# Optimization experiments

Hardware: AMD Instinct MI355X
Metric: run time of the kernel (lower is better)

Reference implementation:

```python
import jax, jax.numpy as jnp
from jax import lax
import numpy as np

D_MODEL = 1024
BATCH = 4
SEQ = 4096
DEPTH = 1
DEC_BATCH = 32
DEC_SEQ = 32
PAST_LEN = 2048

CHUNK = 64
GDN_HEADS = 4
GDN_DK = 128
GDN_DV = 128
GDN_CONV = 4
ATT_HEADS = 8
ATT_DH = 64
BAND_CHUNKS = 8
WINDOW = BAND_CHUNKS * CHUNK
MAX_REL = 128
D_FF = 2816
FFN_CONV = 3
EPS = 1e-6

GDN_QKV = GDN_HEADS * (2 * GDN_DK + GDN_DV)
GDN_Z = GDN_HEADS * GDN_DV
ATT_W = ATT_HEADS * ATT_DH
MIX_WIDTH = GDN_HEADS * GDN_DV + ATT_W
IN_COLS = GDN_QKV + GDN_Z + 2 * GDN_HEADS + 3 * ATT_W


def rmsnorm(x, w):
    xf = x.astype(jnp.float32)
    y = xf * lax.rsqrt(jnp.mean(xf * xf, axis=-1, keepdims=True) + EPS)
    return (y * w.astype(jnp.float32)).astype(x.dtype)


def l2norm(x):
    xf = x.astype(jnp.float32)
    return xf * lax.rsqrt(jnp.sum(xf * xf, axis=-1, keepdims=True) + EPS)


def causal_dwconv(x, prev, w):
    width = w.shape[0]
    t = x.shape[1]
    xp = jnp.concatenate([prev.astype(x.dtype), x], axis=1)
    out = sum(xp[:, i:i + t] * w[i].astype(x.dtype) for i in range(width))
    return out, xp[:, xp.shape[1] - (width - 1):]


def gated_delta_chunked(q, k, v, g, beta, s0, chunk):
    B, T, H, DK = q.shape
    DV = v.shape[-1]
    N = T // chunk
    f32 = jnp.float32

    def blocks(a):
        a = a.astype(f32).reshape((B, N, chunk) + a.shape[2:])
        return jnp.moveaxis(a, (1, 3), (0, 2))

    q = blocks(q) * (DK ** -0.5)
    k = blocks(k)
    v = blocks(v)
    g = blocks(g)
    beta = blocks(beta)
    G = jnp.cumsum(g, axis=-1)
    incl = jnp.tril(jnp.ones((chunk, chunk), bool))
    strict = jnp.tril(jnp.ones((chunk, chunk), bool), k=-1)
    diff = G[..., :, None] - G[..., None, :]
    gam = jnp.where(incl, jnp.exp(jnp.where(incl, diff, 0.0)), 0.0)
    kb = k * beta[..., None]
    a_mat = jnp.where(strict, jnp.einsum('nbhid,nbhjd->nbhij', kb, k) * gam, 0.0)
    eye = jnp.eye(chunk, dtype=f32)
    rhs = jnp.concatenate([v * beta[..., None], kb * jnp.exp(G)[..., None]], axis=-1)
    sol = lax.linalg.triangular_solve(eye + a_mat, rhs, left_side=True, lower=True, unit_diagonal=True)
    u_blk, w_blk = sol[..., :DV], sol[..., DV:]
    qk = jnp.where(incl, jnp.einsum('nbhid,nbhjd->nbhij', q, k) * gam, 0.0)
    qg = q * jnp.exp(G)[..., None]
    kg = k * jnp.exp(G[..., -1:] - G)[..., None]
    decay_last = jnp.exp(G[..., -1])

    def step(S, xs):
        qg_c, kg_c, u_c, w_c, qk_c, dl = xs
        v_new = u_c - jnp.einsum('bhck,bhkv->bhcv', w_c, S)
        o = jnp.einsum('bhck,bhkv->bhcv', qg_c, S) + jnp.einsum('bhij,bhjv->bhiv', qk_c, v_new)
        S = S * dl[..., None, None] + jnp.einsum('bhck,bhcv->bhkv', kg_c, v_new)
        return S, o

    S, o = lax.scan(step, s0.astype(f32), (qg, kg, u_blk, w_blk, qk, decay_last))
    o = jnp.moveaxis(o, (0, 2), (1, 3)).reshape(B, T, H, DV)
    return o, S


def gated_deltanet(qkv, z, b_raw, a_raw, conv_prev, s0, conv_w, a_log, dt_bias, norm_w, chunk):
    B, T, _ = qkv.shape
    qkv, conv_state = causal_dwconv(qkv, conv_prev, conv_w)
    qkv = jax.nn.silu(qkv)
    q, k, v = jnp.split(qkv, [GDN_HEADS * GDN_DK, 2 * GDN_HEADS * GDN_DK], axis=-1)
    q = l2norm(q.reshape(B, T, GDN_HEADS, GDN_DK))
    k = l2norm(k.reshape(B, T, GDN_HEADS, GDN_DK))
    v = v.reshape(B, T, GDN_HEADS, GDN_DV)
    beta = jax.nn.sigmoid(b_raw.astype(jnp.float32))
    g = -jnp.exp(a_log.astype(jnp.float32)) * jax.nn.softplus(a_raw.astype(jnp.float32) + dt_bias.astype(jnp.float32))
    o, S = gated_delta_chunked(q, k, v, g, beta, s0, chunk)
    o = rmsnorm(o.astype(qkv.dtype), norm_w) * jax.nn.silu(z.reshape(B, T, GDN_HEADS, GDN_DV))
    return o.reshape(B, T, GDN_Z), S.astype(s0.dtype), conv_state


def rel_bias_lookup(table, rel):
    idx = jnp.clip(rel, -MAX_REL, MAX_REL) + MAX_REL
    return table[:, idx].astype(jnp.float32)


def band_attention_prompt(q, k, v, table):
    B, T, H, DH = q.shape
    N = T // CHUNK
    nb = BAND_CHUNKS + 1
    qc = q.reshape(B, N, CHUNK, H, DH)
    pad = jnp.zeros((B, WINDOW, H, DH), k.dtype)
    kc = jnp.concatenate([pad, k], axis=1).reshape(B, N + BAND_CHUNKS, CHUNK, H, DH)
    vc = jnp.concatenate([pad, v], axis=1).reshape(B, N + BAND_CHUNKS, CHUNK, H, DH)
    kband = jnp.concatenate([kc[:, m:m + N] for m in range(nb)], axis=2)
    vband = jnp.concatenate([vc[:, m:m + N] for m in range(nb)], axis=2)
    s = jnp.einsum('bnqhd,bnkhd->bnhqk', qc, kband).astype(jnp.float32) * (DH ** -0.5)
    rel = WINDOW + jnp.arange(CHUNK)[:, None] - jnp.arange(nb * CHUNK)[None, :]
    s = s + rel_bias_lookup(table, rel)[None, None]
    key_pos = (jnp.arange(N)[:, None] - BAND_CHUNKS) * CHUNK + jnp.arange(nb * CHUNK)[None, :]
    s = jnp.where((key_pos >= 0)[None, :, None, None, :], s, -jnp.inf)
    p = jax.nn.softmax(s, axis=-1).astype(v.dtype)
    o = jnp.einsum('bnhqk,bnkhd->bnqhd', p, vband)
    return o.reshape(B, T, H, DH)


def band_attention_sample(q, k_new, v_new, k_cache, v_cache, table):
    T = q.shape[1]
    lc = k_cache.shape[1]
    kk = jnp.concatenate([k_cache.astype(k_new.dtype), k_new], axis=1)
    vv = jnp.concatenate([v_cache.astype(v_new.dtype), v_new], axis=1)
    s = jnp.einsum('bqhd,bkhd->bhqk', q, kk).astype(jnp.float32) * (ATT_DH ** -0.5)
    rel = lc + jnp.arange(T)[:, None] - jnp.arange(lc + T)[None, :]
    s = s + rel_bias_lookup(table, rel)[None]
    p = jax.nn.softmax(s, axis=-1).astype(vv.dtype)
    return jnp.einsum('bhqk,bkhd->bqhd', p, vv)


def hybrid_layer(x, band_cache, s0, qkv_prev, ffn_prev, gdn_chunk, lw):
    (norm_mix_pre, w_in, qkv_conv_w, a_log, dt_bias, gdn_norm_w, rel_bias,
     attn_norm_w, w_out, norm_mix_post, norm_ffn_pre, w_gate_up, ffn_conv_w,
     ffn_conv_b, w_down, norm_ffn_post) = lw
    B, T, _ = x.shape
    u = rmsnorm(x, norm_mix_pre)
    p = u @ w_in
    c0 = GDN_QKV
    c1 = c0 + GDN_Z
    c2 = c1 + GDN_HEADS
    c3 = c2 + GDN_HEADS
    c4 = c3 + ATT_W
    c5 = c4 + ATT_W
    qkv_a, z_a, b_a, a_a, q_b, k_b, v_b = jnp.split(p, [c0, c1, c2, c3, c4, c5], axis=-1)
    o_a, s_new, qkv_state = gated_deltanet(qkv_a, z_a, b_a, a_a, qkv_prev, s0, qkv_conv_w,
                                           a_log, dt_bias, gdn_norm_w, gdn_chunk)
    q_b = q_b.reshape(B, T, ATT_HEADS, ATT_DH)
    k_b = k_b.reshape(B, T, ATT_HEADS, ATT_DH)
    v_b = v_b.reshape(B, T, ATT_HEADS, ATT_DH)
    if band_cache is None:
        o_b = band_attention_prompt(q_b, k_b, v_b, rel_bias)
        keep = min(WINDOW, T)
        k_rows, v_rows = k_b[:, T - keep:], v_b[:, T - keep:]
    else:
        o_b = band_attention_sample(q_b, k_b, v_b, band_cache[0], band_cache[1], rel_bias)
        k_rows, v_rows = k_b, v_b
    o_b = rmsnorm(o_b, attn_norm_w).reshape(B, T, ATT_W)
    mix = jnp.concatenate([o_a, o_b], axis=-1) @ w_out
    x = x + rmsnorm(mix, norm_mix_post)
    u = rmsnorm(x, norm_ffn_pre)
    gate, up = jnp.split(u @ w_gate_up, 2, axis=-1)
    gate, ffn_state = causal_dwconv(gate, ffn_prev, ffn_conv_w)
    h = jax.nn.gelu(gate + ffn_conv_b.astype(gate.dtype), approximate=True) * up
    x = x + rmsnorm(h @ w_down, norm_ffn_post)
    return x, k_rows, v_rows, s_new, qkv_state, ffn_state


def setup_inputs(seed: int = 0) -> dict:
    key = jax.random.key(seed)
    ks = jax.random.split(key, 32)
    f32 = jnp.float32
    lc = min(WINDOW, PAST_LEN)

    def nrm(k, shape, scale):
        return jax.random.normal(k, shape, f32) * scale

    def gain(k, n):
        return 1.0 + 0.01 * jax.random.normal(k, (DEPTH, n), f32)

    dt = jnp.exp(jax.random.uniform(ks[9], (DEPTH, GDN_HEADS), f32, np.log(0.001), np.log(0.1)))
    return {
        'x_prompt': nrm(ks[0], (BATCH, SEQ, D_MODEL), 1.0),
        'x_sample': nrm(ks[1], (DEC_BATCH, DEC_SEQ, D_MODEL), 1.0),
        'cache_band_k': nrm(ks[2], (DEPTH, DEC_BATCH, lc, ATT_HEADS, ATT_DH), 1.0),
        'cache_band_v': nrm(ks[3], (DEPTH, DEC_BATCH, lc, ATT_HEADS, ATT_DH), 1.0),
        'state_delta': nrm(ks[4], (DEPTH, DEC_BATCH, GDN_HEADS, GDN_DK, GDN_DV), 0.1),
        'state_qkv_conv': nrm(ks[5], (DEPTH, DEC_BATCH, GDN_CONV - 1, GDN_QKV), 1.0),
        'state_ffn_conv': nrm(ks[6], (DEPTH, DEC_BATCH, FFN_CONV - 1, D_FF), 1.0),
        'norm_mix_pre': gain(ks[7], D_MODEL),
        'w_in': nrm(ks[8], (DEPTH, D_MODEL, IN_COLS), D_MODEL ** -0.5),
        'qkv_conv_w': nrm(ks[10], (DEPTH, GDN_CONV, GDN_QKV), GDN_CONV ** -0.5),
        'a_log': jnp.log(jax.random.uniform(ks[11], (DEPTH, GDN_HEADS), f32, 1.0, 16.0)),
        'dt_bias': dt + jnp.log(-jnp.expm1(-dt)),
        'gdn_norm_w': gain(ks[12], GDN_DV),
        'rel_bias': nrm(ks[13], (DEPTH, ATT_HEADS, 2 * MAX_REL + 1), 0.1),
        'attn_norm_w': gain(ks[14], ATT_DH),
        'w_out': nrm(ks[15], (DEPTH, MIX_WIDTH, D_MODEL), MIX_WIDTH ** -0.5),
        'norm_mix_post': gain(ks[16], D_MODEL),
        'norm_ffn_pre': gain(ks[17], D_MODEL),
        'w_gate_up': nrm(ks[18], (DEPTH, D_MODEL, 2 * D_FF), D_MODEL ** -0.5),
        'ffn_conv_w': nrm(ks[19], (DEPTH, FFN_CONV, D_FF), FFN_CONV ** -0.5),
        'ffn_conv_b': nrm(ks[20], (DEPTH, D_FF), 0.01),
        'w_down': nrm(ks[21], (DEPTH, D_FF, D_MODEL), D_FF ** -0.5),
        'norm_ffn_post': gain(ks[22], D_MODEL),
    }


def _stack(outs, i):
    return jnp.stack([o[i] for o in outs], axis=0)


def reference(x_prompt, x_sample, cache_band_k, cache_band_v, state_delta, state_qkv_conv,
              state_ffn_conv, norm_mix_pre, w_in, qkv_conv_w, a_log, dt_bias, gdn_norm_w,
              rel_bias, attn_norm_w, w_out, norm_mix_post, norm_ffn_pre, w_gate_up,
              ffn_conv_w, ffn_conv_b, w_down, norm_ffn_post):
    weights = (norm_mix_pre, w_in, qkv_conv_w, a_log, dt_bias, gdn_norm_w, rel_bias,
               attn_norm_w, w_out, norm_mix_post, norm_ffn_pre, w_gate_up, ffn_conv_w,
               ffn_conv_b, w_down, norm_ffn_post)
    xp, xs = x_prompt, x_sample
    bp = xp.shape[0]
    outs_p, outs_s = [], []
    for l in range(DEPTH):
        lw = tuple(w[l] for w in weights)
        s0_p = jnp.zeros((bp, GDN_HEADS, GDN_DK, GDN_DV), xp.dtype)
        qkv0_p = jnp.zeros((bp, GDN_CONV - 1, GDN_QKV), xp.dtype)
        ffn0_p = jnp.zeros((bp, FFN_CONV - 1, D_FF), xp.dtype)
        xp, kp, vp, sp, cqp, cfp = hybrid_layer(xp, None, s0_p, qkv0_p, ffn0_p, CHUNK, lw)
        xs, ksm, vsm, ssm, cqs, cfs = hybrid_layer(
            xs, (cache_band_k[l], cache_band_v[l]), state_delta[l], state_qkv_conv[l],
            state_ffn_conv[l], xs.shape[1], lw)
        outs_p.append((kp, vp, sp, cqp, cfp))
        outs_s.append((ksm, vsm, ssm, cqs, cfs))
# ... rest of the reference not shown
```

## Files before the change

### kernel.hip

```cpp
#include <hip/hip_runtime.h>
#include <cstdio>
#include <cstdint>
namespace pg8 {
#define PG8_LAS __attribute__((address_space(3)))
typedef unsigned short bf16_t;
typedef short bf16x8 __attribute__((ext_vector_type(8)));
typedef float f32x4 __attribute__((ext_vector_type(4)));
typedef unsigned u32x4 __attribute__((ext_vector_type(4)));
constexpr int BM = 256, BK = 64, HALF = 128, HTB = HALF * BK * 2  , STAGE_BYTES = 8 * HTB, NXCD = 8, WGM = 8;

__host__ __device__ __forceinline__ int lds_byte(int r, int c) { const int st = (r >> 4) * 2 + (c >> 5), rr = r & 15, cc = c & 31, ob = rr * 64 + cc * 2; return st * 1024 + (ob ^ (((ob >> 9) & 1) << 5)); }
__host__ __device__ __forceinline__ void stage_rc(int b, int& R, int& C) { const int st = b / 1024, sb = b % 1024, swz = sb ^ (((sb >> 9) & 1) << 5); R = (st >> 1) * 16 + swz / 64; C = (st & 1) * 32 + (swz % 64) / 2; }
__host__ __device__ __forceinline__ int perm32(int rho) { const int n = rho >> 4, i = rho & 15; return 8 * (i >> 2) + 4 * n + (i & 3); }

struct Unit { int pm, pn, kq; };
struct Gemm { const bf16_t* A; const bf16_t* Bt; int M, N, K, ld; };

struct StaticOrder {
    int nM, nN, nwg, G, c;
    __host__ __device__ void init(int M, int N, int G_, int c_) { nM = M / BM; nN = N / BM; nwg = nM * nN; G = G_; c = c_; }
    __host__ __device__ bool next(int i, Unit& u) const {
        const long L = (long)i * G + c; if (L >= nwg) return false;
        int wgid = (int)L; { const int q = nwg / NXCD, r = nwg % NXCD, xcd = wgid % NXCD, off = wgid / NXCD; wgid = (xcd < r ? xcd * (q + 1) : r * (q + 1) + (xcd - r) * q) + off; }
        const int nig = WGM * nN, gid = wgid / nig, fm = gid * WGM, gsz = (nM - fm) < WGM ? (nM - fm) : WGM;
// ... 322 lines not shown
__device__ __forceinline__ void phase_prologue(LAS unsigned char* lds, const float* xp, const float* xs, const float* nw, const float* w_in, const float* w_out, const float* w_gu, const float* w_dn,
                                               unsigned char* ws, int vcu, int G, int tid, int lane, int wave) {
    LAS float* scr = (LAS float*)(lds + wave * 8448);
    LAS float* W8T = (LAS float*)(lds + 67584);
    for (int k = tid; k < 1024; k += 512) {
        const f32x4 a = *(const f32x4*)(w_in + (size_t)k * INC + 2048), b = *(const f32x4*)(w_in + (size_t)k * INC + 2052);
        W8T[0 * 1024 + k] = a.x; W8T[1 * 1024 + k] = a.y; W8T[2 * 1024 + k] = a.z; W8T[3 * 1024 + k] = a.w;
        W8T[4 * 1024 + k] = b.x; W8T[5 * 1024 + k] = b.y; W8T[6 * 1024 + k] = b.z; W8T[7 * 1024 + k] = b.w;
    }
    __syncthreads();
    const int gw = vcu * NWAVES + wave, NGW = G * NWAVES;
    bf16* Win_t = (bf16*)(ws + WS_WIN); bf16* Wout_t = (bf16*)(ws + WS_WOUT); bf16* Wgu_t = (bf16*)(ws + WS_WGU); bf16* Wdn_t = (bf16*)(ws + WS_WDN);
    constexpr int I_A = 16 * 64, I_B = 16 * 48, I_O = 16 * 32, I_GU = 16 * 176, I_DN = 44 * 32;
    constexpr int NITEMS = I_A + I_B + I_O + I_GU + I_DN;
    for (int it = gw; it < NITEMS; it += NGW) {
        int r = it;
        if (r < I_A) { p0_transpose_item(w_in, INC, D, 2048, Win_t, 0, scr, r, lane); continue; } r -= I_A;
        if (r < I_B) { p0_transpose_item(w_in + 2056, INC, D, 1536, Win_t, 2048, scr, r, lane); continue; } r -= I_B;
        if (r < I_O) { p0_transpose_item(w_out, D, D, D, Wout_t, 0, scr, r, lane); continue; } r -= I_O;
        if (r < I_GU) { p0_transpose_item(w_gu, 2 * FF, D, 2 * FF, Wgu_t, 0, scr, r, lane); continue; } r -= I_GU;
        p0_transpose_item(w_dn, D, FF, D, Wdn_t, 0, scr, r, lane);
    }
    bf16* U = (bf16*)(ws + WS_U); float* AB = (float*)(ws + WS_AB);
    for (int m = gw; m < M; m += NGW) {
        const float* xrow = m < MP ? xp + (size_t)m * D : xs + (size_t)(m - MP) * D;
        f32x4 v[4]; float s = 0.f;
#pragma unroll
        for (int j = 0; j < 4; ++j) { v[j] = ((const f32x4*)xrow)[lane + 64 * j]; s += (v[j].x * v[j].x + v[j].y * v[j].y) + (v[j].z * v[j].z + v[j].w * v[j].w); }
        const float rstd = rsq_(wave_sum(s) * (1.f / D) + EPS);
        unsigned long long* o8 = (unsigned long long*)(U + (size_t)m * D) + lane;
#pragma unroll
        for (int j = 0; j < 4; ++j) { const f32x4 g = ((const f32x4*)nw)[lane + 64 * j]; v[j] = v[j] * rstd * g;
            o8[64 * j] = (unsigned long long)pk2(v[j].x, v[j].y) | ((unsigned long long)pk2(v[j].z, v[j].w) << 32); }
        float dv = 0.f;
#pragma unroll
        for (int jj = 0; jj < 8; ++jj) { float acc = 0.f;
#pragma unroll
            for (int j = 0; j < 4; ++j) { const f32x4 w = *(const LAS f32x4*)(W8T + jj * 1024 + 4 * lane + 256 * j); acc += (v[j].x * w.x + v[j].y * w.y) + (v[j].z * w.z + v[j].w * w.w); }
            acc = wave_sum(acc); if (lane == jj) dv = acc; }
        if (lane < 8) AB[(size_t)m * 8 + lane] = dv;
    }
}

__device__ __forceinline__ void phase_copy_outputs(const bf16* P, float* out, int gtid, int nth) {
    for (int e = gtid; e < 4 * 512 * 512; e += nth) { const int b = e >> 18, j = (e >> 9) & 511, c = e & 511; const size_t row = (size_t)(b * SEQ + 3584 + j) * NIN;
        out[O_BKP + e] = bf1(P[row + PC_KB + c]); out[O_BVP + e] = bf1(P[row + PC_VB + c]); }
    for (int e = gtid; e < 32 * 32 * 512; e += nth) { const int r = e >> 9, c = e & 511; const size_t row = (size_t)(MP + r) * NIN;
        out[O_BKS + e] = bf1(P[row + PC_KB + c]); out[O_BVS + e] = bf1(P[row + PC_VB + c]); }
    for (int e = gtid; e < 4 * 3 * 1536; e += nth) { const int b = e / 4608, i = (e / 1536) % 3, c = e % 1536; out[O_QCP + e] = bf1(P[(size_t)(b * SEQ + 4093 + i) * NIN + c]); }
    for (int e = gtid; e < 32 * 3 * 1536; e += nth) { const int b = e / 4608, i = (e / 1536) % 3, c = e % 1536; out[O_QCS + e] = bf1(P[(size_t)(MP + b * 32 + 29 + i) * NIN + c]); }
}

__device__ __forceinline__ bf16x8 pack8(const f32x4& a, const f32x4& b) { const v4u t = {pk2(a[0], a[1]), pk2(a[2], a[3]), pk2(b[0], b[1]), pk2(b[2], b[3])}; return __builtin_bit_cast(bf16x8, t); }
__device__ __forceinline__ int kperm(int k) { const int kk = k & 31; return (k & ~31) | (8 * ((kk & 15) >> 2) + (kk & 3) + 4 * (kk >> 4)); }
__device__ __forceinline__ void gdn_pre_unit(LAS unsigned char* lds, int u, const bf16* P, const float* AB, const float* st_qkv, const float* conv_w, const float* a_log, const float* dt_bias,
                                             bf16* gmain, bf16* gqk, bf16* gs, float* DL, int tid, int lane, int wave) {
    LAS float* RHS = (LAS float*)(lds + 0);
    LAS bf16* QB = (LAS bf16*)(lds + 65536);
    LAS bf16* KB = (LAS bf16*)(lds + 82944);
    LAS bf16* RAW = (LAS bf16*)(lds + 100352);
    LAS bf16* KGT = (LAS bf16*)(lds + 117760);
    LAS bf16* AMN = (LAS bf16*)(lds + 117760);
    LAS float* TD = (LAS float*)(lds + 117760 + 10240);
    LAS bf16* TB = (LAS bf16*)(lds + 117760 + 14336);
    LAS float* SMG = (LAS float*)(lds + 136192);
    const bool prompt = u < 1024;
    int b, h, n, m0, valid; bf16 *o_w, *o_qg, *o_kgt, *o_ut, *o_qk;
    if (prompt) { b = u >> 8; h = (u >> 6) & 3; n = u & 63; m0 = b * SEQ + n * 64; valid = 64; bf16* base = gmain + (size_t)u * 32768; o_w = base; o_qg = base + 8192; o_kgt = base + 16384; o_ut = base + 24576; o_qk = gqk + (size_t)u * 4096; }
    else { const int su = u - 1024; b = su >> 2; h = su & 3; n = 0; m0 = MP + b * 32; valid = 32; bf16* base = gs + (size_t)su * 36864; o_w = base; o_qg = base + 8192; o_kgt = base + 16384; o_ut = base + 24576; o_qk = base + 32768; }
    if (wave == 0) {
        const int i = lane; const bool v = i < valid;
        const float araw = v ? AB[(size_t)(m0 + i) * 8 + 4 + h] : 0.f, braw = v ? AB[(size_t)(m0 + i) * 8 + h] : 0.f;
        const float A = expf(a_log[h]); const float x = araw + dt_bias[h];
        const float sp = x > 20.f ? x : log1pf(expf(x));
        const float g = v ? -A * sp : 0.f; const float beta = v ? 1.f / (1.f + expf(-braw)) : 0.f;
        float Gc = g;
#pragma unroll
        for (int off = 1; off < 64; off <<= 1) { const float t = __shfl_up(Gc, off); if (lane >= off) Gc += t; }
        const float Gl = __shfl(Gc, 63);
        SMG[i] = Gc; SMG[64 + i] = beta; SMG[128 + i] = expf(Gc); SMG[192 + i] = expf(Gl - Gc);
        if (lane == 0) DL[u] = expf(Gl);
    }
    __syncthreads();
#pragma unroll 1
    for (int part = 0; part < 3; ++part) {
        const int pcol = (part == 0 ? 512 : part == 1 ? 0 : 1024) + h * 128;
#pragma unroll
        for (int pass = 0; pass < 3; ++pass) {
            const int rr = (tid >> 4) + 32 * pass, ch = tid & 15;
            if (rr < 67) {
                v4u val = {0u, 0u, 0u, 0u};
                if (prompt) { const int ts = n * 64 - 3 + rr; if (ts >= 0) val = *(const v4u*)(P + (size_t)(b * SEQ + ts) * NIN + pcol + ch * 8); }
                else { if (rr < 3) { const float* s = st_qkv + ((size_t)b * 3 + rr) * 1536 + pcol + ch * 8; const f32x4 a = *(const f32x4*)s, c = *(const f32x4*)(s + 4); val = (v4u){pk2(a.x, a.y), pk2(a.z, a.w), pk2(c.x, c.y), pk2(c.z, c.w)}; }
                       else if (rr - 3 < 32) val = *(const v4u*)(P + (size_t)(MP + b * 32 + rr - 3) * NIN + pcol + ch * 8); }
                *(LAS v4u*)(RAW + rr * 128 + ch * 8) = val;
            }
        }
        __syncthreads();
        float w0[4], w1[4];
#pragma unroll
        for (int i = 0; i < 4; ++i) { const f32x2 t = *(const f32x2*)(conv_w + i * 1536 + pcol + 2 * lane); w0[i] = t.x; w1[i] = t.y; }
#pragma unroll 2
        for (int rq = 0; rq < 8; ++rq) {
            const int r = wave * 8 + rq;
            float y0 = 0.f, y1 = 0.f;
#pragma unroll
            for (int i = 0; i < 4; ++i) { const unsigned xw = *(const LAS unsigned*)(RAW + (r + i) * 128 + 2 * lane); y0 += w0[i] * bflo(xw); y1 += w1[i] * bfhi(xw); }
            float s0 = y0 * sigmoidf_(y0), s1 = y1 * sigmoidf_(y1);
            if (r >= valid) { s0 = 0.f; s1 = 0.f; }
            if (part == 2) { const float be = SMG[64 + r]; *(LAS f32x2*)(RHS + r * 256 + 2 * lane) = (f32x2){s0 * be, s1 * be}; }
            else {
                const float rinv = rsq_(wave_sum(s0 * s0 + s1 * s1) + EPS);
                if (part == 0) { const float k0 = s0 * rinv, k1 = s1 * rinv; *(LAS unsigned*)(KB + r * 136 + 2 * lane) = pk2(k0, k1);
                    const float be = SMG[64 + r] * SMG[128 + r]; *(LAS f32x2*)(RHS + r * 256 + 128 + 2 * lane) = (f32x2){k0 * be, k1 * be};
                    const float egl = SMG[192 + r]; KGT[(2 * lane) * 64 + kperm(r)] = f2bf(k0 * egl); KGT[(2 * lane + 1) * 64 + kperm(r)] = f2bf(k1 * egl); }
                else { const float sc = rinv * 0.08838834764831845f; const float q0 = s0 * sc, q1 = s1 * sc; *(LAS unsigned*)(QB + r * 136 + 2 * lane) = pk2(q0, q1);
                    const float eg = SMG[128 + r]; *(unsigned*)(o_qg + r * 128 + kperm(2 * lane)) = pk2(q0 * eg, q1 * eg); }
            }
        }
        __syncthreads();
        if (part == 0) {
#pragma unroll
            for (int k = 0; k < 2; ++k) { const int pi = tid + 512 * k; *(v4u*)(o_kgt + pi * 8) = *(const LAS v4u*)(KGT + pi * 8); }
        }
    }
    {
        const int mat = wave >> 2, ti = (wave >> 1) & 1, tj = wave & 1, r32 = lane & 31, hi = lane >> 5;
        const LAS bf16* Ab = (mat == 0 ? KB : QB) + (32 * ti + r32) * 136 + 8 * hi;
        const LAS bf16* Bb = KB + (32 * tj + r32) * 136 + 8 * hi;
        f32x16 acc;
#pragma unroll
        for (int r = 0; r < 16; ++r) acc[r] = 0.f;
#pragma unroll
        for (int s = 0; s < 8; ++s) acc = MFMA32(*(const LAS bf16x8*)(Ab + 16 * s), *(const LAS bf16x8*)(Bb + 16 * s), acc);
        const int j = 32 * tj + r32; const float Gj = SMG[j];
#pragma unroll
        for (int r = 0; r < 16; ++r) { const int i = 32 * ti + crow(r, hi); const float dec = expf(fminf(SMG[i] - Gj, 0.f));
            if (mat == 0) { const float av = (i > j) ? acc[r] * SMG[64 + i] * dec : 0.f; AMN[i * 80 + kperm(j)] = f2bf(-av); if ((i >> 4) == (j >> 4)) TD[(i >> 4) * 256 + (i & 15) * 16 + (j & 15)] = av; }
            else o_qk[i * 64 + kperm(j)] = f2bf((i >= j) ? acc[r] * dec : 0.f); }
    }
    __syncthreads();
    if (wave == 0) {
        const int bb = lane >> 4, c = lane & 15; float y[16];
        const LAS float* tdp = TD + bb * 256;
#pragma unroll
        for (int i = 0; i < 16; ++i) { float a[16];
#pragma unroll
            for (int j4 = 0; j4 < 4; ++j4) if (4 * j4 < i) { const f32x4 t = *(const LAS f32x4*)(tdp + i * 16 + 4 * j4); a[4 * j4] = t.x; a[4 * j4 + 1] = t.y; a[4 * j4 + 2] = t.z; a[4 * j4 + 3] = t.w; }
            float s0 = (i == c) ? 1.f : 0.f, s1 = 0.f;
#pragma unroll
            for (int j = 0; j < i; ++j) { if (j & 1) s1 = fmaf(-a[j], y[j], s1); else s0 = fmaf(-a[j], y[j], s0); }
            y[i] = s0 + s1;
            const int pc = 8 * (c >> 2) + (c & 3);
            TB[(bb * 16 + i) * 32 + pc] = f2bf(y[i]); TB[(bb * 16 + i) * 32 + pc + 4] = 0; }
    }
    __syncthreads();
    {
        const int cl = lane & 15, q = lane >> 4;
        const f32x4 zero4 = {0.f, 0.f, 0.f, 0.f};
        const LAS unsigned char* amn = (const LAS unsigned char*)AMN + cl * 160 + q * 16;
        const LAS unsigned char* tbp = (const LAS unsigned char*)TB + cl * 64 + q * 16;
#pragma unroll 1
        for (int nt = 0; nt < 2; ++nt) {
            const int col = 32 * wave + 16 * nt + cl;
            f32x4 X[4];
#pragma unroll
            for (int b4 = 0; b4 < 4; ++b4) {
                f32x4 R;
#pragma unroll
                for (int r = 0; r < 4; ++r) R[r] = RHS[(16 * b4 + 4 * q + r) * 256 + col];
                if (b4 == 1) R = MFMA16(*(const LAS bf16x8*)(amn + 16 * 160), pack8(X[0], zero4), R);
                if (b4 == 2) R = MFMA16(*(const LAS bf16x8*)(amn + 32 * 160), pack8(X[0], X[1]), R);
                if (b4 == 3) { R = MFMA16(*(const LAS bf16x8*)(amn + 48 * 160), pack8(X[0], X[1]), R); R = MFMA16(*(const LAS bf16x8*)(amn + 48 * 160 + 64), pack8(X[2], zero4), R); }
                X[b4] = MFMA16(*(const LAS bf16x8*)(tbp + b4 * 16 * 64), pack8(R, zero4), zero4);
            }
            if (wave < 4) {
#pragma unroll
                for (int b4 = 0; b4 < 4; ++b4) *(v2u*)(o_ut + col * 64 + 16 * b4 + 4 * q) = (v2u){pk2(X[b4][0], X[b4][1]), pk2(X[b4][2], X[b4][3])};
            } else { const int pk = kperm(col - 128);
#pragma unroll
                for (int b4 = 0; b4 < 4; ++b4)
#pragma unroll
                    for (int r = 0; r < 4; ++r) o_w[(16 * b4 + 4 * q + r) * 128 + pk] = f2bf(X[b4][r]); }
        }
    }
    __syncthreads();
}

constexpr int SB_W = 0, SB_QG = 18432, SB_KGT = 36864, SB_QK = 57344, SB_UT = 67584, SB_SIZE = 76800;
__device__ __forceinline__ bf16x8 ldfrag(const LAS unsigned char* p) { return *(const LAS bf16x8*)p; }
// ... 28 lines not shown
#undef LD_LOAD
#undef LD_WRITE
    } else {
        const int cl = lane & 15, q = lane >> 4, cw = wave, c0 = 64 * half + 16 * cw;
        f32x4 S[8];
#pragma unroll
        for (int mt = 0; mt < 8; ++mt)
#pragma unroll
            for (int r = 0; r < 4; ++r) S[mt][r] = S0 ? S0[(16 * mt + 4 * q + r) * 128 + c0 + cl] : 0.f;
        const unsigned laneoff = (unsigned)q * (4u * D * 2u) + (unsigned)(c0 + cl) * 2u;
        dumpoff += (unsigned)lane * 2u;
        const int dlbits = (int)__float_as_uint(lane < nsteps ? DLp[lane] : 1.f);
#define SCAN_STEP(n, buf) do { \
        SCAN_BAR();                                            \
        if (prog && tid == 0) __hip_atomic_store(prog, (unsigned)(n) + 1u, RLX_AGENT); \
        const LAS unsigned char* bb_ = lds + (buf) * SB_SIZE; \
        const float dl_ = __uint_as_float(__builtin_amdgcn_readlane(dlbits, (n))); \
        bf16x8 Sb_[4]; \
        _Pragma("unroll") for (int ks = 0; ks < 4; ++ks) Sb_[ks] = pack8(S[2 * ks], S[2 * ks + 1]); \
        f32x4 vn_[4], o_[4]; \
        _Pragma("unroll") for (int mt = 0; mt < 4; ++mt) { \
            f32x4 aw_ = {0.f, 0.f, 0.f, 0.f}, ao_ = {0.f, 0.f, 0.f, 0.f}; \
            const LAS unsigned char* wp_ = bb_ + SB_W + (16 * mt + cl) * 288 + q * 16; const LAS unsigned char* qp_ = bb_ + SB_QG + (16 * mt + cl) * 288 + q * 16; \
            _Pragma("unroll") for (int ks = 0; ks < 4; ++ks) { aw_ = MFMA16(ldfrag(wp_ + ks * 64), Sb_[ks], aw_); ao_ = MFMA16(ldfrag(qp_ + ks * 64), Sb_[ks], ao_); } \
            const v2u uu_ = *(const LAS v2u*)(bb_ + SB_UT + (16 * cw + cl) * 144 + (16 * mt + 4 * q) * 2); \
            vn_[mt] = (f32x4){bflo(uu_.x) - aw_[0], bfhi(uu_.x) - aw_[1], bflo(uu_.y) - aw_[2], bfhi(uu_.y) - aw_[3]}; \
            o_[mt] = ao_; } \
        bf16x8 Vb_[2]; \
        _Pragma("unroll") for (int ks = 0; ks < 2; ++ks) Vb_[ks] = pack8(vn_[2 * ks], vn_[2 * ks + 1]); \
        _Pragma("unroll") for (int mt = 0; mt < 4; ++mt) { const LAS unsigned char* kp_ = bb_ + SB_QK + (16 * mt + cl) * 160 + q * 16; \
            _Pragma("unroll") for (int ks = 0; ks < 2; ++ks) o_[mt] = MFMA16(ldfrag(kp_ + ks * 64), Vb_[ks], o_[mt]); } \
        _Pragma("unroll") for (int mt = 0; mt < 8; ++mt) { S[mt] = S[mt] * dl_; const LAS unsigned char* kp_ = bb_ + SB_KGT + (16 * mt + cl) * 160 + q * 16; \
            _Pragma("unroll") for (int ks = 0; ks < 2; ++ks) S[mt] = MFMA16(ldfrag(kp_ + ks * 64), Vb_[ks], S[mt]); } \
        _Pragma("unroll") for (int mt = 0; mt < 4; ++mt) _Pragma("unroll") for (int r = 0; r < 4; ++r) { const int row_ = 16 * mt + 4 * q + r; \
            const unsigned off_ = (row_ < nrows) ? (unsigned)(n) * (64u * D * 2u) + (unsigned)(16 * mt + r) * (D * 2u) + laneoff : dumpoff; \
            *(bf16*)((char*)MX + off_) = f2bf(o_[mt][r]); } \
    } while (0)
#pragma unroll 1
        for (int n = 0; n < nsteps; n += 2) {
            SCAN_STEP(n, 0);
            if (n + 1 < nsteps) SCAN_STEP(n + 1, 1);
        }
#undef SCAN_STEP
#pragma unroll
        for (int mt = 0; mt < 8; ++mt)
#pragma unroll
            for (int r = 0; r < 4; ++r) Sout[(16 * mt + 4 * q + r) * 128 + c0 + cl] = S[mt][r];
    }
    __syncthreads();
}
#undef SCAN_BAR

__device__ __forceinline__ void scan_helper(gu32* prog, const bf16* gmain, size_t main_stride, const bf16* gqk, size_t qk_stride, float* sink, int tid, int lane) {
    constexpr int AHEAD = 6;
    unsigned acc = 0u;
    const unsigned vmain = (unsigned)tid * 128u, vqk = (unsigned)(tid & 63) * 128u;
#pragma unroll 1
    for (int n = 0; n < 64; ++n) {
        if (n > AHEAD) {
            if (lane == 0) { unsigned sp = 0u; while ((int)__hip_atomic_load(prog, RLX_AGENT) < n - AHEAD && ++sp < 200000u) __builtin_amdgcn_s_sleep(16); }
        }
        const unsigned a = *(const unsigned*)((const char*)(gmain + (size_t)n * main_stride) + vmain);
        const unsigned c = *(const unsigned*)((const char*)(gqk + (size_t)n * qk_stride) + vqk);
        acc ^= a ^ c;
    }
    if (acc == 0x9e3779b9u) *sink = 0.f;
}

__device__ __forceinline__ void phase_gdn_finish(const bf16* P, bf16* MIXIN, const float* gnw, int gw, int NGW, int lane) {
    const f32x2 gw2 = *(const f32x2*)(gnw + 2 * lane);
    for (int it = gw; it < M * 4; it += NGW) {
        const int m = it >> 2, h = it & 3;
        unsigned* op = (unsigned*)(MIXIN + (size_t)m * D + h * 128) + lane;
        const unsigned ow = *op, zw = *((const unsigned*)(P + (size_t)m * NIN + PC_Z + h * 128) + lane);
        const float o0 = bflo(ow), o1 = bfhi(ow), z0 = bflo(zw), z1 = bfhi(zw);
        const float rstd = rsq_(wave_sum(o0 * o0 + o1 * o1) * (1.f / 128.f) + EPS);
        *op = pk2(o0 * rstd * gw2.x * z0 * sigmoidf_(z0), o1 * rstd * gw2.y * z1 * sigmoidf_(z1));
    }
}

constexpr int ATT_WAVE_LDS = 18944;
constexpr float LOG2E = 1.4426950408889634f;
typedef short v4i16_t __attribute__((ext_vector_type(4)));
__device__ __forceinline__ s16x4 vtr(const LAS unsigned char* p) { return __builtin_bit_cast(s16x4, __builtin_amdgcn_ds_read_tr16_b64_v4i16((LAS v4i16_t*)p)); }
__device__ __forceinline__ void attn_item(LAS unsigned char* wl, int it, int& bt_h, const bf16* P, const float* ck, const float* cv, const float* relb, const float* anw, bf16* MIXIN, int lane) {
    LAS unsigned char* KL = wl; LAS unsigned char* VL = wl + 9216; LAS float* SC = (LAS float*)(wl + 17408); LAS float* BT = (LAS float*)(wl + 17664);
    const int r32 = lane & 31, hi = lane >> 5;
    const bool sample = it < 256;
    int b, h, n = 0, half = 0, mq, t0, t1;
    if (sample) { b = it >> 3; h = it & 7; mq = MP + b * 32; t0 = 0; t1 = 9; }
    else { const int idx = it - 256; half = idx & 1; n = (idx >> 1) & 63; h = (idx >> 7) & 7; b = idx >> 10; mq = b * SEQ + n * 64 + half * 32; t0 = n > 8 ? n - 8 : 0; t1 = n + 1; }
    if (h != bt_h) { for (int k = lane; k < 257; k += 64) BT[k] = relb[h * 257 + k] * LOG2E; bt_h = h; }
    bf16x8 qr[4];
#pragma unroll
    for (int d0 = 0; d0 < 4; ++d0) qr[d0] = *(const bf16x8*)(P + (size_t)(mq + r32) * NIN + PC_QB + h * 64 + d0 * 16 + hi * 8);
    float mrun = -1e30f, lrun = 0.f; f32x16 o0, o1;
#pragma unroll
    for (int r = 0; r < 16; ++r) { o0[r] = 0.f; o1[r] = 0.f; }
    const int ti = lane & 15, blk = (lane >> 4) & 1;
    const LAS unsigned char* vbase = VL + (4 * hi + (ti >> 2)) * 128 + (blk * 16 + 4 * (ti & 3)) * 2;
    v4u kvr[8], vvr[8];
#define ATT_LOADT(tt) do { const char* tb_ = (const char*)(P + (sample ? (size_t)MP + b * 32 : (size_t)b * SEQ + (size_t)(tt) * 64) * NIN + h * 64); \
        _Pragma("unroll") for (int i8 = 0; i8 < 8; ++i8) { kvr[i8] = *(const v4u*)(tb_ + i8 * (8 * NIN * 2) + PC_KB * 2 + loff); vvr[i8] = *(const v4u*)(tb_ + i8 * (8 * NIN * 2) + PC_VB * 2 + loff); \
            if (sample && i8 >= 4) { kvr[i8] = (v4u){0u, 0u, 0u, 0u}; vvr[i8] = (v4u){0u, 0u, 0u, 0u}; } } } while (0)
    const unsigned loff = (unsigned)(lane >> 3) * (unsigned)(NIN * 2) + (unsigned)(lane & 7) * 16u;
    if (!sample) ATT_LOADT(t0);
#pragma unroll 1
    for (int t = t0; t < t1; ++t) {
        int relbase; bool maskhalf = false;
        if (sample && t < 8) {
            relbase = 512 - 64 * t;
            int lq_ = lane; asm volatile("" : "+v"(lq_));
#pragma unroll
            for (int i8 = 0; i8 < 8; ++i8) { const int idx = i8 * 64 + lq_, key = idx >> 3, c8 = idx & 7; const size_t off = (((size_t)b * 512 + 64 * t + key) * 8 + h) * 64 + c8 * 8;
                const f32x4 ka = *(const f32x4*)(ck + off), kb = *(const f32x4*)(ck + off + 4), va = *(const f32x4*)(cv + off), vb = *(const f32x4*)(cv + off + 4);
                *(LAS v4u*)(KL + key * 144 + c8 * 16) = (v4u){pk2(ka.x, ka.y), pk2(ka.z, ka.w), pk2(kb.x, kb.y), pk2(kb.z, kb.w)};
                *(LAS v4u*)(VL + key * 128 + c8 * 16) = (v4u){pk2(va.x, va.y), pk2(va.z, va.w), pk2(vb.x, vb.y), pk2(vb.z, vb.w)}; }
// ... 82 lines not shown
            for (int j = 0; j < 4; ++j) v[j] += ((const f32x4*)(slab + ((size_t)k * MS + (m - MP)) * D))[lane + 64 * j]; }
    }
}
__device__ __forceinline__ void phase_rows1(const float* xp, const float* xs, const bf16* mixb, const float* slab, int ns, const float* w_post, const float* w_pre2, float* out, bf16* U, int gw, int NGW, int lane) {
    for (int m = gw; m < M; m += NGW) {
        const float* xrow = m < MP ? xp + (size_t)m * D : xs + (size_t)(m - MP) * D;
        f32x4 v[4], xv[4]; float s = 0.f;
        load_gemm_row(v, mixb, slab, ns, m, lane);
#pragma unroll
        for (int j = 0; j < 4; ++j) { xv[j] = ((const f32x4*)xrow)[lane + 64 * j]; s += (v[j].x * v[j].x + v[j].y * v[j].y) + (v[j].z * v[j].z + v[j].w * v[j].w); }
        const float rstd = rsq_(wave_sum(s) * (1.f / D) + EPS); float s2 = 0.f;
#pragma unroll
        for (int j = 0; j < 4; ++j) { const f32x4 g = ((const f32x4*)w_post)[lane + 64 * j]; v[j] = xv[j] + v[j] * rstd * g; ((f32x4*)(out + (size_t)m * D))[lane + 64 * j] = v[j];
            s2 += (v[j].x * v[j].x + v[j].y * v[j].y) + (v[j].z * v[j].z + v[j].w * v[j].w); }
        const float rstd2 = rsq_(wave_sum(s2) * (1.f / D) + EPS);
        unsigned long long* o8 = (unsigned long long*)(U + (size_t)m * D) + lane;
#pragma unroll
        for (int j = 0; j < 4; ++j) { const f32x4 g = ((const f32x4*)w_pre2)[lane + 64 * j]; const f32x4 t = v[j] * rstd2 * g;
            o8[64 * j] = (unsigned long long)pk2(t.x, t.y) | ((unsigned long long)pk2(t.z, t.w) << 32); }
    }
}
__device__ __forceinline__ void phase_rows2(const bf16* dnb, const float* slab, int ns, const float* w, float* out, int gw, int NGW, int lane) {
    for (int m = gw; m < M; m += NGW) {
        f32x4 v[4]; float s = 0.f;
        load_gemm_row(v, dnb, slab, ns, m, lane);
#pragma unroll
        for (int j = 0; j < 4; ++j) s += (v[j].x * v[j].x + v[j].y * v[j].y) + (v[j].z * v[j].z + v[j].w * v[j].w);
        const float rstd = rsq_(wave_sum(s) * (1.f / D) + EPS);
#pragma unroll
        for (int j = 0; j < 4; ++j) { const f32x4 g = ((const f32x4*)w)[lane + 64 * j]; f32x4* op = (f32x4*)(out + (size_t)m * D) + lane + 64 * j; *op = *op + v[j] * rstd * g; }
    }
}
__device__ __forceinline__ float gelu_tanh(float x) { const float y = 0.7978845608028654f * (x + 0.044715f * x * x * x); const float t = 1.f - 2.f * __builtin_amdgcn_rcpf(1.f + __builtin_amdgcn_exp2f(2.8853900817779268f * y)); return 0.5f * x * (1.f + t); }
__device__ __forceinline__ void unpack8(const v4u t, float (&g)[8]) { g[0] = bflo(t.x); g[1] = bfhi(t.x); g[2] = bflo(t.y); g[3] = bfhi(t.y); g[4] = bflo(t.z); g[5] = bfhi(t.z); g[6] = bflo(t.w); g[7] = bfhi(t.w); }
__device__ __forceinline__ void phase_h(const bf16* Gt, bf16* UP, const float* st_ffn, const float* cw, const float* cb, float* out, int gtid, int nth) {
    constexpr int CG = FF / 8, RB = 16, NRB = M / RB;
    for (int task = gtid; task < NRB * CG; task += nth) {
        const int rb = task / CG, c = (task % CG) * 8; const int m0 = rb * RB;
        const bool smp = m0 >= MP; const int tl = smp ? 32 : SEQ;
        int tpos = smp ? ((m0 - MP) & 31) : (m0 & (SEQ - 1)); const int bsm = smp ? ((m0 - MP) >> 5) : (m0 >> 12);
        float w0[8], w1[8], w2[8], bb[8];
        { const f32x4 a = *(const f32x4*)(cw + c), b2 = *(const f32x4*)(cw + c + 4); w0[0] = a.x; w0[1] = a.y; w0[2] = a.z; w0[3] = a.w; w0[4] = b2.x; w0[5] = b2.y; w0[6] = b2.z; w0[7] = b2.w; }
        { const f32x4 a = *(const f32x4*)(cw + FF + c), b2 = *(const f32x4*)(cw + FF + c + 4); w1[0] = a.x; w1[1] = a.y; w1[2] = a.z; w1[3] = a.w; w1[4] = b2.x; w1[5] = b2.y; w1[6] = b2.z; w1[7] = b2.w; }
        { const f32x4 a = *(const f32x4*)(cw + 2 * FF + c), b2 = *(const f32x4*)(cw + 2 * FF + c + 4); w2[0] = a.x; w2[1] = a.y; w2[2] = a.z; w2[3] = a.w; w2[4] = b2.x; w2[5] = b2.y; w2[6] = b2.z; w2[7] = b2.w; }
        { const f32x4 a = *(const f32x4*)(cb + c), b2 = *(const f32x4*)(cb + c + 4); bb[0] = a.x; bb[1] = a.y; bb[2] = a.z; bb[3] = a.w; bb[4] = b2.x; bb[5] = b2.y; bb[6] = b2.z; bb[7] = b2.w; }
        float g0[8], g1[8];
        if (tpos >= 2) { unpack8(*(const v4u*)(Gt + (size_t)(m0 - 2) * FF + c), g0); unpack8(*(const v4u*)(Gt + (size_t)(m0 - 1) * FF + c), g1); }
        else if (smp) {
#pragma unroll
            for (int e = 0; e < 8; ++e) { g0[e] = st_ffn[((size_t)bsm * 2 + 0) * FF + c + e]; g1[e] = st_ffn[((size_t)bsm * 2 + 1) * FF + c + e]; } }
        else {
#pragma unroll
            for (int e = 0; e < 8; ++e) { g0[e] = 0.f; g1[e] = 0.f; } }
#pragma unroll 4
        for (int i = 0; i < RB; ++i) {
            const int m = m0 + i;
            float g2[8], up[8], hv[8];
            unpack8(*(const v4u*)(Gt + (size_t)m * FF + c), g2); unpack8(*(const v4u*)(UP + (size_t)m * FF + c), up);
#pragma unroll
            for (int e = 0; e < 8; ++e) { const float x = w0[e] * g0[e] + w1[e] * g1[e] + w2[e] * g2[e] + bb[e]; hv[e] = gelu_tanh(x) * up[e]; }
            *(v4u*)(UP + (size_t)m * FF + c) = (v4u){pk2(hv[0], hv[1]), pk2(hv[2], hv[3]), pk2(hv[4], hv[5]), pk2(hv[6], hv[7])};
            if (tpos + i >= tl - 2) { const int k = tpos + i - (tl - 2); float* op = (smp ? out + O_FCS : out + O_FCP) + ((size_t)bsm * 2 + k) * FF + c;
#pragma unroll
                for (int e = 0; e < 8; ++e) op[e] = g2[e]; }
#pragma unroll
            for (int e = 0; e < 8; ++e) { g0[e] = g1[e]; g1[e] = g2[e]; }
        }
    }
}

#ifndef MK_N_LAUNCHES
#define MK_N_LAUNCHES 1
#endif
constexpr int NPH = 11;
constexpr int N_LAUNCHES = MK_N_LAUNCHES;
struct Args { const float* in[23]; float* out; unsigned char* ws; int ph_lo, ph_hi, li, pad; };
__global__ void __launch_bounds__(NWAVES * 64, 2) hybrid_fwd(Args args) {
    extern __shared__ __attribute__((aligned(16))) unsigned char lds_raw[];
    LAS unsigned char* lds = (LAS unsigned char*)lds_raw;
    volatile LAS unsigned* MISC = (volatile LAS unsigned*)(lds + MISC_OFF);
    const int tid = threadIdx.x, lane = tid & 63, wave = __builtin_amdgcn_readfirstlane(tid >> 6);
    const int G = gridDim.x; const int bx = blockIdx.x; const int vcu = (G % 8 == 0) ? (bx % 8) * (G / 8) + bx / 8 : bx;
    unsigned char* ws = args.ws; float* out = args.out;
    gu32* ctl = (gu32*)(ws + WS_CTL);
#define x_prompt (args.in[0])
#define x_sample (args.in[1])
#define cache_k (args.in[2])
#define cache_v (args.in[3])
#define state_delta (args.in[4])
#define state_qkv (args.in[5])
#define state_ffn (args.in[6])
#define norm_mix_pre (args.in[7])
#define w_in (args.in[8])
#define qkv_conv_w (args.in[9])
#define a_log (args.in[10])
#define dt_bias (args.in[11])
#define gdn_norm_w (args.in[12])
#define rel_bias (args.in[13])
#define attn_norm_w (args.in[14])
#define w_out (args.in[15])
#define norm_mix_post (args.in[16])
#define norm_ffn_pre (args.in[17])
#define w_gate_up (args.in[18])
#define ffn_conv_w (args.in[19])
#define ffn_conv_b (args.in[20])
#define w_down (args.in[21])
#define norm_ffn_post (args.in[22])
// ... 130 lines not shown
```

Before: 965.9 us.

## Load conv inputs into registers, DPP row reductions, batch scan prefetch, unroll FFN conv

The GDN pre-unit now loads the short-conv input window and conv weights straight from global memory into registers for all three parts up front. This removes the LDS staging buffer and the per-part barriers. Row L2 norms use DPP 16-lane sums plus readlanes, and the transposed decayed-k tile is written with packed vector stores. The pairwise decay uses exp2, the scan prefetch helper issues four chunks of loads per poll with a larger lookahead, and the FFN conv loop is unrolled further. The trade-off is higher register pressure from holding 33 words per part plus weights, which may reduce occupancy.

```diff
diff --git a/kernel.hip b/kernel.hip
--- a/kernel.hip
+++ b/kernel.hip
@@ -398,6 +398,13 @@
 }
 
 __device__ __forceinline__ bf16x8 pack8(const f32x4& a, const f32x4& b) { const v4u t = {pk2(a[0], a[1]), pk2(a[2], a[3]), pk2(b[0], b[1]), pk2(b[2], b[3])}; return __builtin_bit_cast(bf16x8, t); }
+__device__ __forceinline__ float dpp_sum16(float v) {
+    v += __uint_as_float((unsigned)__builtin_amdgcn_update_dpp(0, (int)__float_as_uint(v), 0xB1, 0xF, 0xF, true));
+    v += __uint_as_float((unsigned)__builtin_amdgcn_update_dpp(0, (int)__float_as_uint(v), 0x4E, 0xF, 0xF, true));
+    v += __uint_as_float((unsigned)__builtin_amdgcn_update_dpp(0, (int)__float_as_uint(v), 0x141, 0xF, 0xF, true));
+    v += __uint_as_float((unsigned)__builtin_amdgcn_update_dpp(0, (int)__float_as_uint(v), 0x140, 0xF, 0xF, true));
+    return v;
+}
 __device__ __forceinline__ int kperm(int k) { const int kk = k & 31; return (k & ~31) | (8 * ((kk & 15) >> 2) + (kk & 3) + 4 * (kk >> 4)); }
 __device__ __forceinline__ void gdn_pre_unit(LAS unsigned char* lds, int u, const bf16* P, const float* AB, const float* st_qkv, const float* conv_w, const float* a_log, const float* dt_bias,
                                              bf16* gmain, bf16* gqk, bf16* gs, float* DL, int tid, int lane, int wave) {
@@ -414,6 +421,25 @@
     int b, h, n, m0, valid; bf16 *o_w, *o_qg, *o_kgt, *o_ut, *o_qk;
     if (prompt) { b = u >> 8; h = (u >> 6) & 3; n = u & 63; m0 = b * SEQ + n * 64; valid = 64; bf16* base = gmain + (size_t)u * 32768; o_w = base; o_qg = base + 8192; o_kgt = base + 16384; o_ut = base + 24576; o_qk = gqk + (size_t)u * 4096; }
     else { const int su = u - 1024; b = su >> 2; h = su & 3; n = 0; m0 = MP + b * 32; valid = 32; bf16* base = gs + (size_t)su * 36864; o_w = base; o_qg = base + 8192; o_kgt = base + 16384; o_ut = base + 24576; o_qk = base + 32768; }
+    unsigned xr[3][11];
+    if (prompt) {
+#pragma unroll
+        for (int part = 0; part < 3; ++part) { const int pcol = (part == 0 ? 512 : part == 1 ? 0 : 1024) + h * 128 + 2 * lane;
+#pragma unroll
+            for (int j = 0; j < 11; ++j) { const int ts = n * 64 - 3 + wave * 8 + j; const unsigned val = *(const unsigned*)(P + (size_t)(b * SEQ + (ts < 0 ? 0 : ts)) * NIN + pcol); xr[part][j] = ts < 0 ? 0u : val; } }
+    } else {
+#pragma unroll
+        for (int part = 0; part < 3; ++part) { const int pcol = (part == 0 ? 512 : part == 1 ? 0 : 1024) + h * 128 + 2 * lane;
+#pragma unroll
+            for (int j = 0; j < 11; ++j) { const int pr = wave * 8 + j - 3; const int prc = pr < 0 ? 0 : (pr > 31 ? 31 : pr); const unsigned val = *(const unsigned*)(P + (size_t)(MP + b * 32 + prc) * NIN + pcol); xr[part][j] = (pr < 0 || pr > 31) ? 0u : val; }
+#pragma unroll
+            for (int j = 0; j < 3; ++j) { const int rr = wave * 8 + j; const f32x2 sv = *(const f32x2*)(st_qkv + ((size_t)b * 3 + (rr > 2 ? 2 : rr)) * 1536 + pcol); if (rr < 3) xr[part][j] = pk2(sv.x, sv.y); } }
+    }
+    float cw0[3][4], cw1[3][4];
+#pragma unroll
+    for (int part = 0; part < 3; ++part)
+#pragma unroll
+        for (int i = 0; i < 4; ++i) { const f32x2 t = *(const f32x2*)(conv_w + i * 1536 + (part == 0 ? 512 : part == 1 ? 0 : 1024) + h * 128 + 2 * lane); cw0[part][i] = t.x; cw1[part][i] = t.y; }
     if (wave == 0) {
         const int i = lane; const bool v = i < valid;
         const float araw = v ? AB[(size_t)(m0 + i) * 8 + 4 + h] : 0.f, braw = v ? AB[(size_t)(m0 + i) * 8 + h] : 0.f;
@@ -428,48 +454,44 @@
         if (lane == 0) DL[u] = expf(Gl);
     }
     __syncthreads();
-#pragma unroll 1
+    const int r0 = wave * 8;
+#pragma unroll
     for (int part = 0; part < 3; ++part) {
-        const int pcol = (part == 0 ? 512 : part == 1 ? 0 : 1024) + h * 128;
-#pragma unroll
-        for (int pass = 0; pass < 3; ++pass) {
-            const int rr = (tid >> 4) + 32 * pass, ch = tid & 15;
-            if (rr < 67) {
-                v4u val = {0u, 0u, 0u, 0u};
-                if (prompt) { const int ts = n * 64 - 3 + rr; if (ts >= 0) val = *(const v4u*)(P + (size_t)(b * SEQ + ts) * NIN + pcol + ch * 8); }
-                else { if (rr < 3) { const float* s = st_qkv + ((size_t)b * 3 + rr) * 1536 + pcol + ch * 8; const f32x4 a = *(const f32x4*)s, c = *(const f32x4*)(s + 4); val = (v4u){pk2(a.x, a.y), pk2(a.z, a.w), pk2(c.x, c.y), pk2(c.z, c.w)}; }
-                       else if (rr - 3 < 32) val = *(const v4u*)(P + (size_t)(MP + b * 32 + rr - 3) * NIN + pcol + ch * 8); }
-                *(LAS v4u*)(RAW + rr * 128 + ch * 8) = val;
-            }
-        }
-        __syncthreads();
-        float w0[4], w1[4];
-#pragma unroll
-        for (int i = 0; i < 4; ++i) { const f32x2 t = *(const f32x2*)(conv_w + i * 1536 + pcol + 2 * lane); w0[i] = t.x; w1[i] = t.y; }
-#pragma unroll 2
-        for (int rq = 0; rq < 8; ++rq) {
-            const int r = wave * 8 + rq;
-            float y0 = 0.f, y1 = 0.f;
-#pragma unroll
-            for (int i = 0; i < 4; ++i) { const unsigned xw = *(const LAS unsigned*)(RAW + (r + i) * 128 + 2 * lane); y0 += w0[i] * bflo(xw); y1 += w1[i] * bfhi(xw); }
-            float s0 = y0 * sigmoidf_(y0), s1 = y1 * sigmoidf_(y1);
-            if (r >= valid) { s0 = 0.f; s1 = 0.f; }
-            if (part == 2) { const float be = SMG[64 + r]; *(LAS f32x2*)(RHS + r * 256 + 2 * lane) = (f32x2){s0 * be, s1 * be}; }
-            else {
-                const float rinv = rsq_(wave_sum(s0 * s0 + s1 * s1) + EPS);
-                if (part == 0) { const float k0 = s0 * rinv, k1 = s1 * rinv; *(LAS unsigned*)(KB + r * 136 + 2 * lane) = pk2(k0, k1);
-                    const float be = SMG[64 + r] * SMG[128 + r]; *(LAS f32x2*)(RHS + r * 256 + 128 + 2 * lane) = (f32x2){k0 * be, k1 * be};
-                    const float egl = SMG[192 + r]; KGT[(2 * lane) * 64 + kperm(r)] = f2bf(k0 * egl); KGT[(2 * lane + 1) * 64 + kperm(r)] = f2bf(k1 * egl); }
-                else { const float sc = rinv * 0.08838834764831845f; const float q0 = s0 * sc, q1 = s1 * sc; *(LAS unsigned*)(QB + r * 136 + 2 * lane) = pk2(q0, q1);
-                    const float eg = SMG[128 + r]; *(unsigned*)(o_qg + r * 128 + kperm(2 * lane)) = pk2(q0 * eg, q1 * eg); }
-            }
-        }
-        __syncthreads();
-        if (part == 0) {
-#pragma unroll
-            for (int k = 0; k < 2; ++k) { const int pi = tid + 512 * k; *(v4u*)(o_kgt + pi * 8) = *(const LAS v4u*)(KGT + pi * 8); }
-        }
-    }
+        float s0[8], s1[8], rinv[8];
+#pragma unroll
+        for (int rq = 0; rq < 8; ++rq) { float y0 = 0.f, y1 = 0.f;
+#pragma unroll
+            for (int i = 0; i < 4; ++i) { const unsigned xw = xr[part][rq + i]; y0 += cw0[part][i] * bflo(xw); y1 += cw1[part][i] * bfhi(xw); }
+            s0[rq] = y0 * sigmoidf_(y0); s1[rq] = y1 * sigmoidf_(y1);
+            if (r0 + rq >= valid) { s0[rq] = 0.f; s1[rq] = 0.f; } }
+        if (part != 2) {
+#pragma unroll
+            for (int rq = 0; rq < 8; ++rq) { const int tb = (int)__float_as_uint(dpp_sum16(s0[rq] * s0[rq] + s1[rq] * s1[rq]));
+                const float tot = (__uint_as_float(__builtin_amdgcn_readlane(tb, 0)) + __uint_as_float(__builtin_amdgcn_readlane(tb, 16))) + (__uint_as_float(__builtin_amdgcn_readlane(tb, 32)) + __uint_as_float(__builtin_amdgcn_readlane(tb, 48)));
+                rinv[rq] = rsq_(tot + EPS); }
+        }
+        if (part == 2) {
+#pragma unroll
+            for (int rq = 0; rq < 8; ++rq) { const int r = r0 + rq; const float be = SMG[64 + r]; *(LAS f32x2*)(RHS + r * 256 + 2 * lane) = (f32x2){s0[rq] * be, s1[rq] * be}; }
+        } else if (part == 0) {
+            float kg0[8], kg1[8];
+#pragma unroll
+            for (int rq = 0; rq < 8; ++rq) { const int r = r0 + rq; const float k0 = s0[rq] * rinv[rq], k1 = s1[rq] * rinv[rq]; *(LAS unsigned*)(KB + r * 136 + 2 * lane) = pk2(k0, k1);
+                const float be = SMG[64 + r] * SMG[128 + r]; *(LAS f32x2*)(RHS + r * 256 + 128 + 2 * lane) = (f32x2){k0 * be, k1 * be};
+                const float egl = SMG[192 + r]; kg0[rq] = k0 * egl; kg1[rq] = k1 * egl; }
+            const int pa = kperm(r0), pb = kperm(r0 + 4);
+            *(LAS v2u*)(KGT + (2 * lane) * 64 + pa) = (v2u){pk2(kg0[0], kg0[1]), pk2(kg0[2], kg0[3])}; *(LAS v2u*)(KGT + (2 * lane) * 64 + pb) = (v2u){pk2(kg0[4], kg0[5]), pk2(kg0[6], kg0[7])};
+            *(LAS v2u*)(KGT + (2 * lane + 1) * 64 + pa) = (v2u){pk2(kg1[0], kg1[1]), pk2(kg1[2], kg1[3])}; *(LAS v2u*)(KGT + (2 * lane + 1) * 64 + pb) = (v2u){pk2(kg1[4], kg1[5]), pk2(kg1[6], kg1[7])};
+        } else {
+#pragma unroll
+            for (int rq = 0; rq < 8; ++rq) { const int r = r0 + rq; const float sc = rinv[rq] * 0.08838834764831845f; const float q0 = s0[rq] * sc, q1 = s1[rq] * sc; *(LAS unsigned*)(QB + r * 136 + 2 * lane) = pk2(q0, q1);
+                const float eg = SMG[128 + r]; *(unsigned*)(o_qg + r * 128 + kperm(2 * lane)) = pk2(q0 * eg, q1 * eg); }
+        }
+    }
+    __syncthreads();
+#pragma unroll
+    for (int k = 0; k < 2; ++k) { const int pi = tid + 512 * k; *(v4u*)(o_kgt + pi * 8) = *(const LAS v4u*)(KGT + pi * 8); }
+    __syncthreads();
     {
         const int mat = wave >> 2, ti = (wave >> 1) & 1, tj = wave & 1, r32 = lane & 31, hi = lane >> 5;
         const LAS bf16* Ab = (mat == 0 ? KB : QB) + (32 * ti + r32) * 136 + 8 * hi;
@@ -481,7 +503,7 @@
         for (int s = 0; s < 8; ++s) acc = MFMA32(*(const LAS bf16x8*)(Ab + 16 * s), *(const LAS bf16x8*)(Bb + 16 * s), acc);
         const int j = 32 * tj + r32; const float Gj = SMG[j];
 #pragma unroll
-        for (int r = 0; r < 16; ++r) { const int i = 32 * ti + crow(r, hi); const float dec = expf(fminf(SMG[i] - Gj, 0.f));
+        for (int r = 0; r < 16; ++r) { const int i = 32 * ti + crow(r, hi); const float dec = __builtin_amdgcn_exp2f(1.4426950408889634f * fminf(SMG[i] - Gj, 0.f));
             if (mat == 0) { const float av = (i > j) ? acc[r] * SMG[64 + i] * dec : 0.f; AMN[i * 80 + kperm(j)] = f2bf(-av); if ((i >> 4) == (j >> 4)) TD[(i >> 4) * 256 + (i & 15) * 16 + (j & 15)] = av; }
             else o_qk[i * 64 + kperm(j)] = f2bf((i >= j) ? acc[r] * dec : 0.f); }
     }
@@ -616,17 +638,19 @@
 #undef SCAN_BAR
 
 __device__ __forceinline__ void scan_helper(gu32* prog, const bf16* gmain, size_t main_stride, const bf16* gqk, size_t qk_stride, float* sink, int tid, int lane) {
-    constexpr int AHEAD = 6;
+    constexpr int AHEAD = 8, RND = 4;
     unsigned acc = 0u;
     const unsigned vmain = (unsigned)tid * 128u, vqk = (unsigned)(tid & 63) * 128u;
 #pragma unroll 1
-    for (int n = 0; n < 64; ++n) {
+    for (int n = 0; n < 64; n += RND) {
         if (n > AHEAD) {
             if (lane == 0) { unsigned sp = 0u; while ((int)__hip_atomic_load(prog, RLX_AGENT) < n - AHEAD && ++sp < 200000u) __builtin_amdgcn_s_sleep(16); }
         }
-        const unsigned a = *(const unsigned*)((const char*)(gmain + (size_t)n * main_stride) + vmain);
-        const unsigned c = *(const unsigned*)((const char*)(gqk + (size_t)n * qk_stride) + vqk);
-        acc ^= a ^ c;
+        unsigned a[RND], c[RND];
+#pragma unroll
+        for (int k = 0; k < RND; ++k) { a[k] = *(const unsigned*)((const char*)(gmain + (size_t)(n + k) * main_stride) + vmain); c[k] = *(const unsigned*)((const char*)(gqk + (size_t)(n + k) * qk_stride) + vqk); }
+#pragma unroll
+        for (int k = 0; k < RND; ++k) acc ^= a[k] ^ c[k];
     }
     if (acc == 0x9e3779b9u) *sink = 0.f;
 }
@@ -815,7 +839,7 @@
         else {
 #pragma unroll
             for (int e = 0; e < 8; ++e) { g0[e] = 0.f; g1[e] = 0.f; } }
-#pragma unroll 4
+#pragma unroll 8
         for (int i = 0; i < RB; ++i) {
             const int m = m0 + i;
             float g2[8], up[8], hv[8];
```

Result: faster. 915.9 us (-5.2%).
